# Kernel tuning notes

Measured on AMD Instinct MI355X. Metric: run time of the kernel, lower is better.

Reference implementation:

```python
"""Two layers of a hybrid decoder trunk with three parallel causal token mixers.

Each layer: h = RMSNorm(x); one combined input projection of h is split into
  A) multi-scale retention (RetNet, chunkwise-recurrent form, rotary q/k, per-head GroupNorm),
  B) forgetting attention (FoX: softmax attention with cumulative log-forget-gate bias), swept in 128-query blocks,
  C) multi-scale causal pooling (PoolFormer: trailing means over 2/4/8/16 positions minus identity,
     per-group linear map, per-channel scale),
each branch multiplied by its own SiLU gate path, projected to D_MODEL, merged with per-channel
sigmoid gates computed from h (one gate per branch), then one output projection and a residual add.
A final RMSNorm follows the last layer.

Inputs: x (BATCH, SEQ, D_MODEL) float32 plus per-layer stacked parameters.
Output: (BATCH, SEQ, D_MODEL).
"""
import jax, jax.numpy as jnp
from jax import lax
import numpy as np

D_MODEL = 2048
BATCH = 8
SEQ = 2048
DEPTH = 2

HEAD_DIM = 128
RET_WIDTH = D_MODEL // 2
N_RET_HEADS = RET_WIDTH // HEAD_DIM
FOX_WIDTH = D_MODEL // 2
N_FOX_HEADS = FOX_WIDTH // HEAD_DIM
POOL_WIDTH = D_MODEL // 2
POOL_WINDOWS = (2, 4, 8, 16)
N_POOL_GROUPS = len(POOL_WINDOWS)
POOL_GROUP_DIM = POOL_WIDTH // N_POOL_GROUPS
N_BRANCH = 3
RET_CHUNK = 128
Q_BLOCK = 128
ROPE_THETA = 10000.0
EPS = 1e-6
NEG_INF = -1e30
C_IN = 4 * RET_WIDTH + 4 * FOX_WIDTH + N_FOX_HEADS + 2 * POOL_WIDTH + N_BRANCH * D_MODEL


def rms_norm(x, g):
    xf = x.astype(jnp.float32)
    y = xf * lax.rsqrt(jnp.mean(xf * xf, axis=-1, keepdims=True) + EPS)
    return (y * g.astype(jnp.float32)).astype(x.dtype)


def rotary(t, pos):
    half = t.shape[-1] // 2
    inv = ROPE_THETA ** (-jnp.arange(half, dtype=jnp.float32) / half)
    ang = pos.astype(jnp.float32)[:, None] * inv[None, :]
    cos = jnp.cos(ang)[None, :, None, :]
    sin = jnp.sin(ang)[None, :, None, :]
    t1, t2 = t[..., :half], t[..., half:]
    return jnp.concatenate([t1 * cos - t2 * sin, t1 * sin + t2 * cos], axis=-1)


def retention(q, k, v):
    '''Chunkwise-recurrent multi-scale retention. q,k: (B,S,H,dk), v: (B,S,H,dv), float32.'''
    bsz, s, h, dk = q.shape
    dv = v.shape[-1]
    n = s // RET_CHUNK
    pos = jnp.arange(s)
    q = rotary(q, pos)
    k = rotary(k, pos) * (dk ** -0.5)
    log_g = jnp.log1p(-jnp.exp2(-5.0 - jnp.arange(h, dtype=jnp.float32)))
    idx = jnp.arange(RET_CHUNK, dtype=jnp.float32)
    diff = idx[:, None] - idx[None, :]
    decay = jnp.where(diff >= 0, jnp.exp(log_g[:, None, None] * jnp.maximum(diff, 0.0)), 0.0)
    xi = jnp.exp(log_g[:, None] * (idx + 1.0))[None, :, :, None]
    zeta = jnp.exp(log_g[:, None] * (RET_CHUNK - 1.0 - idx))[None, :, :, None]
    g_chunk = jnp.exp(log_g * RET_CHUNK)[None, :, None, None]

    def chunks(t):
        return t.reshape(bsz, n, RET_CHUNK, h, t.shape[-1]).transpose(1, 0, 3, 2, 4)

    def step(state, qkv):
        qc, kc, vc = qkv
        inner = jnp.einsum('bhqd,bhkd->bhqk', qc, kc) * decay
        out = (jnp.einsum('bhqk,bhkv->bhqv', inner, vc)
               + jnp.einsum('bhqd,bhdv->bhqv', qc, state) * xi)
        state = g_chunk * state + jnp.einsum('bhkd,bhkv->bhdv', kc * zeta, vc)
        return state, out

    state0 = jnp.zeros((bsz, h, dk, dv), jnp.float32)
    _, outs = lax.scan(step, state0, (chunks(q), chunks(k), chunks(v)))
    return outs.transpose(1, 0, 3, 2, 4).reshape(bsz, s, h, dv)


def head_group_norm(y, g):
    mu = jnp.mean(y, axis=-1, keepdims=True)
    var = jnp.mean(jnp.square(y - mu), axis=-1, keepdims=True)
    yn = (y - mu) * lax.rsqrt(var + EPS)
    return yn * g.astype(jnp.float32).reshape(y.shape[-2], y.shape[-1])


def forgetting_attention(q, k, v, f_logit):
    '''FoX attention. q,k,v: (B,S,H,d) float32; f_logit: (B,S,H). Causal, 128-query blocks.'''
    bsz, s, h, d = q.shape
    n = s // Q_BLOCK
    scale = d ** -0.5
    c = jnp.cumsum(jax.nn.log_sigmoid(f_logit), axis=1).transpose(0, 2, 1)
    qh = q.transpose(0, 2, 1, 3)
    kh = k.transpose(0, 2, 1, 3)
    vh = v.transpose(0, 2, 1, 3)
    qb = qh.reshape(bsz, h, n, Q_BLOCK, d).transpose(2, 0, 1, 3, 4)
    cb = c.reshape(bsz, h, n, Q_BLOCK).transpose(2, 0, 1, 3)
    qpos = jnp.arange(s).reshape(n, Q_BLOCK)
    kpos = jnp.arange(s)

    def block(args):
        qi, ci, pi = args
        logits = (jnp.einsum('bhqd,bhkd->bhqk', qi, kh) * scale
                  + ci[..., None] - c[:, :, None, :])
        logits = jnp.where(pi[:, None] >= kpos[None, :], logits, NEG_INF)
        p = jax.nn.softmax(logits, axis=-1)
        return jnp.einsum('bhqk,bhkd->bhqd', p, vh)

    out = lax.map(block, (qb, cb, qpos))
    return out.transpose(1, 0, 3, 2, 4).reshape(bsz, s, h, d)


def pool_mixer(u, w_pool, pool_scale):
    '''Causal multi-scale pooling. u: (B,S,P) float32; w_pool: (G,Dg,Dg); pool_scale: (P,).'''
    bsz, s, p = u.shape
    cs = jnp.cumsum(u, axis=1)
    t = jnp.arange(s, dtype=jnp.float32) + 1.0
    groups = []
    for gi, w in enumerate(POOL_WINDOWS):
        sl = slice(gi * POOL_GROUP_DIM, (gi + 1) * POOL_GROUP_DIM)
        csg = cs[..., sl]
        prev = jnp.pad(csg, ((0, 0), (w, 0), (0, 0)))[:, :s]
        mean = (csg - prev) / jnp.minimum(t, float(w))[None, :, None]
        groups.append(mean - u[..., sl])
    pooled = jnp.stack(groups, axis=2)
    mixed = jnp.einsum('bsgc,gcd->bsgd', pooled, w_pool.astype(jnp.float32)).reshape(bsz, s, p)
    return mixed * pool_scale.astype(jnp.float32)


def hybrid_layer(x, norm_g, w_in, ret_gn_g, fox_b_f, pool_w, pool_scale,
                 w_ret_branch, w_fox_branch, w_pool_branch, w_out):
    bsz, s, _ = x.shape
    h = rms_norm(x, norm_g)
    proj = jnp.matmul(h, w_in).astype(jnp.float32)
    sizes = [RET_WIDTH] * 4 + [FOX_WIDTH] * 4 + [N_FOX_HEADS] + [POOL_WIDTH] * 2 + [D_MODEL] * N_BRANCH
    cuts = np.cumsum(sizes)[:-1].tolist()
    (rq, rk, rv, rz, fq, fk, fv, fz, ff, pu, pz, ga, gb, gc) = jnp.split(proj, cuts, axis=-1)

    hs = (bsz, s, N_RET_HEADS, HEAD_DIM)
    y_ret = retention(rq.reshape(hs), rk.reshape(hs), rv.reshape(hs))
    y_ret = head_group_norm(y_ret, ret_gn_g).reshape(bsz, s, RET_WIDTH) * jax.nn.silu(rz)

    hs = (bsz, s, N_FOX_HEADS, HEAD_DIM)
    f_logit = ff + fox_b_f.astype(jnp.float32)
    y_fox = forgetting_attention(fq.reshape(hs), fk.reshape(hs), fv.reshape(hs), f_logit)
    y_fox = y_fox.reshape(bsz, s, FOX_WIDTH) * jax.nn.silu(fz)

    y_pool = pool_mixer(pu, pool_w, pool_scale) * jax.nn.silu(pz)

    merged = (jax.nn.sigmoid(ga) * jnp.matmul(y_ret, w_ret_branch.astype(jnp.float32))
              + jax.nn.sigmoid(gb) * jnp.matmul(y_fox, w_fox_branch.astype(jnp.float32))
              + jax.nn.sigmoid(gc) * jnp.matmul(y_pool, w_pool_branch.astype(jnp.float32)))
    out = jnp.matmul(merged, w_out.astype(jnp.float32))
    return x + out.astype(x.dtype)


def setup_inputs(seed: int = 0) -> dict:
    key = jax.random.key(seed)
    ks = jax.random.split(key, 13)
    f32 = jnp.float32
    x = jax.random.normal(ks[0], (BATCH, SEQ, D_MODEL), f32)
    norm_g = 1.0 + 0.02 * jax.random.normal(ks[1], (DEPTH, D_MODEL), f32)
    w_in = jax.random.normal(ks[2], (DEPTH, D_MODEL, C_IN), f32) * (D_MODEL ** -0.5)
    ret_gn_g = 1.0 + 0.02 * jax.random.normal(ks[3], (DEPTH, RET_WIDTH), f32)
    fox_b_f = 2.0 + 0.5 * jax.random.normal(ks[4], (DEPTH, N_FOX_HEADS), f32)
    pool_w = jax.random.normal(ks[5], (DEPTH, N_POOL_GROUPS, POOL_GROUP_DIM, POOL_GROUP_DIM), f32) * (POOL_GROUP_DIM ** -0.5)
    pool_scale = 1.0 + 0.02 * jax.random.normal(ks[6], (DEPTH, POOL_WIDTH), f32)
    w_ret_branch = jax.random.normal(ks[7], (DEPTH, RET_WIDTH, D_MODEL), f32) * (RET_WIDTH ** -0.5)
    w_fox_branch = jax.random.normal(ks[8], (DEPTH, FOX_WIDTH, D_MODEL), f32) * (FOX_WIDTH ** -0.5)
    w_pool_branch = jax.random.normal(ks[9], (DEPTH, POOL_WIDTH, D_MODEL), f32) * (POOL_WIDTH ** -0.5)
    w_out = jax.random.normal(ks[10], (DEPTH, D_MODEL, D_MODEL), f32) * (D_MODEL ** -0.5)
    final_g = 1.0 + 0.02 * jax.random.normal(ks[11], (D_MODEL,), f32)
    return {'x': x, 'norm_g': norm_g, 'w_in': w_in, 'ret_gn_g': ret_gn_g, 'fox_b_f': fox_b_f,
            'pool_w': pool_w, 'pool_scale': pool_scale, 'w_ret_branch': w_ret_branch,
            'w_fox_branch': w_fox_branch, 'w_pool_branch': w_pool_branch, 'w_out': w_out,
            'final_g': final_g}


def reference(x, norm_g, w_in, ret_gn_g, fox_b_f, pool_w, pool_scale,
              w_ret_branch, w_fox_branch, w_pool_branch, w_out, final_g):
    for layer in range(DEPTH):
        x = hybrid_layer(x, norm_g[layer], w_in[layer], ret_gn_g[layer], fox_b_f[layer],
                         pool_w[layer], pool_scale[layer], w_ret_branch[layer],
                         w_fox_branch[layer], w_pool_branch[layer], w_out[layer])
    return rms_norm(x, final_g)
```

## Files before the change

kernel.hip:

```cpp
#include <hip/hip_runtime.h>
#include <hip/hip_cooperative_groups.h>
#include <cstdio>
#include <cstdint>
namespace cg = cooperative_groups;
#ifndef PHM
#define PHM 255
#endif
#ifndef PHC2
#define PHC2 7
#endif
#ifndef REPM
#define REPM 0
#endif

#define LAS __attribute__((address_space(3)))
typedef unsigned short bf16_t;
typedef short bf16x8 __attribute__((ext_vector_type(8)));
typedef float f32x4 __attribute__((ext_vector_type(4)));
typedef float f32x16 __attribute__((ext_vector_type(16)));
typedef unsigned u32x4 __attribute__((ext_vector_type(4)));
typedef unsigned u32x2 __attribute__((ext_vector_type(2)));

constexpr int BATCH = 8, SEQ = 2048, DM = 2048, M = BATCH * SEQ, NH = 8, CIN = 16392, NP = 16384, DEPTH = 2;
constexpr int COL_RQ = 0, COL_RK = 1024, COL_RV = 2048, COL_RZ = 3072, COL_FQ = 4096, COL_FK = 5120, COL_FV = 6144, COL_FZ = 7168,
// ... 627 lines not shown
    for (int e = 0; e < 8; ++e) s[e] = 0.f;
#pragma unroll
    for (int j = 0; j < W - 1; ++j) { s[0] += bflo(L[j].x); s[1] += bfhi(L[j].x); s[2] += bflo(L[j].y); s[3] += bfhi(L[j].y); s[4] += bflo(L[j].z); s[5] += bfhi(L[j].z); s[6] += bflo(L[j].w); s[7] += bfhi(L[j].w); }
#pragma unroll
    for (int k = 0; k < 8; ++k) {
        const u32x4 nw = L[k + W - 1];
        s[0] += bflo(nw.x); s[1] += bfhi(nw.x); s[2] += bflo(nw.y); s[3] += bfhi(nw.y); s[4] += bflo(nw.z); s[5] += bfhi(nw.z); s[6] += bflo(nw.w); s[7] += bfhi(nw.w);
        const int n = (t0 + k + 1 < W) ? (t0 + k + 1) : W;
        const float inv = 1.0f / (float)n;
        u32x4 o;
        o.x = pk2(s[0] * inv - bflo(nw.x), s[1] * inv - bfhi(nw.x)); o.y = pk2(s[2] * inv - bflo(nw.y), s[3] * inv - bfhi(nw.y));
        o.z = pk2(s[4] * inv - bflo(nw.z), s[5] * inv - bfhi(nw.z)); o.w = pk2(s[6] * inv - bflo(nw.w), s[7] * inv - bfhi(nw.w));
        *(u32x4*)(PO + (size_t)(r0 + k) * 1024 + col) = o;
        const u32x4 od = L[k];
        s[0] -= bflo(od.x); s[1] -= bfhi(od.x); s[2] -= bflo(od.y); s[3] -= bfhi(od.y); s[4] -= bflo(od.z); s[5] -= bfhi(od.z); s[6] -= bflo(od.w); s[7] -= bfhi(od.w);
    }
}
__device__ __forceinline__ void c1_pooled_unit(const Params& p, int unit) {
    const int tid = tid_l(), lane = tid & 63, w8 = __builtin_amdgcn_readfirstlane(tid >> 6);
    const bf16_t* PROJ = (const bf16_t*)(p.ws + WS_PROJ);
    bf16_t* PO = (bf16_t*)(p.ws + WS_POOLED);
    const int g = w8 & 3, col = g * 256 + (lane & 31) * 8;
    const int strip = (w8 >> 2) * 2 + (lane >> 5);
#pragma unroll 1
    for (int pass = 0; pass < 2; ++pass) {
        const int r0 = unit * 64 + strip * 16 + pass * 8;
        if (g == 0) pooled_rows<2>(PROJ, PO, r0, col);
        else if (g == 1) pooled_rows<4>(PROJ, PO, r0, col);
        else if (g == 2) pooled_rows<8>(PROJ, PO, r0, col);
        else pooled_rows<16>(PROJ, PO, r0, col);
    }
}

__device__ __forceinline__ void c1_cumsum_unit(const Params& p, int b) {
    const int tid = tid_l(), lane = tid & 63, h = tid >> 6;
    const float* lsig = (const float*)(p.ws + WS_LSIG) + ((size_t)b * SEQ + lane) * 8 + h;
    float* cum = (float*)(p.ws + WS_CUM) + (size_t)(b * 8 + h) * SEQ + lane;
    float v[32];
#pragma unroll
    for (int i = 0; i < 32; ++i) v[i] = lsig[(size_t)i * 64 * 8];
    float carry = 0.f;
#pragma unroll
    for (int i = 0; i < 32; ++i) {
        float inc = v[i];
#pragma unroll
        for (int o = 1; o < 64; o <<= 1) { const float t = __shfl_up(inc, o); if (lane >= o) inc += t; }
        inc += carry;
        cum[i * 64] = inc * LOG2E;
        carry = __shfl(inc, 63);
    }
}

__device__ __forceinline__ void phase_c1(LAS unsigned char* lds, int layer) {
    const Params p = loadp(); int G, bx, vcu; geom(G, bx, vcu); layer = launder_s(layer);
    constexpr int NU = 1024 + 1024 + 256 + 8;
    for (int u = vcu; u < NU; u += G) {
        if (u < 1024) c1_chunk_unit<true>(p, lds, layer, u);
        else if (u < 2048) c1_chunk_unit<false>(p, lds, layer, u - 1024);
        else if (u < 2304) c1_pooled_unit(p, u - 2048);
        else c1_cumsum_unit(p, u - 2304);
    }
}

__device__ __forceinline__ void phase_c1b() {
    const Params p = loadp(); int G, bx, vcu; geom(G, bx, vcu);
    const float* ST = (const float*)(p.ws + WS_STATE);
    bf16_t* SC = (bf16_t*)(p.ws + WS_STATEC);
    for (int idx = vcu * NTHREADS + tid_l(); idx < 64 * 4096; idx += G * NTHREADS) {
        const int bh = idx >> 12, e4 = idx & 4095, h = bh & 7;
        const float gch = exp2f(log1pf(-exp2f(-5.0f - (float)h)) * LOG2E * 128.0f);
        const size_t off0 = (size_t)bh * 16 * 16384 + e4 * 4;
        f32x4 sv[15];
#pragma unroll
        for (int c = 0; c < 15; ++c) sv[c] = *(const f32x4*)(ST + off0 + (size_t)c * 16384);
        f32x4 run = (f32x4){0.f, 0.f, 0.f, 0.f};
#pragma unroll
        for (int c = 1; c < 16; ++c) {
            run = run * gch + sv[c - 1];
            u32x2 w; w.x = pk2(run.x, run.y); w.y = pk2(run.z, run.w);
            *(u32x2*)(SC + off0 + (size_t)c * 16384) = w;
        }
    }
}

__device__ __forceinline__ bf16x8 pack8(const f32x16& v, int base) {
    u32x4 w; w.x = pk2(v[base + 0], v[base + 1]); w.y = pk2(v[base + 2], v[base + 3]); w.z = pk2(v[base + 4], v[base + 5]); w.w = pk2(v[base + 6], v[base + 7]);
    return __builtin_bit_cast(bf16x8, w);
}

__device__ __forceinline__ void attn_block(const Params& p, LAS unsigned char* lds, int bh, int qb) {
    const int tid = tid_l(), lane = tid & 63, w = __builtin_amdgcn_readfirstlane(tid >> 6), l31 = lane & 31, hh = lane >> 5;
    const int b = bh >> 3, h = bh & 7;
    const bf16_t* PROJ = (const bf16_t*)(p.ws + WS_PROJ);
    const bf16_t* VTF = (const bf16_t*)(p.ws + WS_VTF) + (size_t)bh * 128 * SEQ;
    const float* cum = (const float*)(p.ws + WS_CUM) + (size_t)bh * SEQ;
    bf16_t* Y = (bf16_t*)(p.ws + WS_Y);
    const size_t rowbase = (size_t)b * SEQ;
    const int qrow = 256 * qb + 32 * w + l31;
    bf16x8 Qf[8];
    { const bf16_t* qp = PROJ + (rowbase + qrow) * NP + COL_FQ + h * 128 + 8 * hh;
#pragma unroll
      for (int ks = 0; ks < 8; ++ks) Qf[ks] = *(const bf16x8*)(qp + 16 * ks); }
    bf16x8 Qone;
    { u32x4 o; o.x = hh ? 0u : 0x3F803F80u; o.y = hh ? 0u : 0x00003F80u; o.z = 0u; o.w = 0u; Qone = __builtin_bit_cast(bf16x8, o); }
    const int ntiles = 4 * (qb + 1), wlast = 4 * qb + (w >> 1);
    const bf16_t* ksrc[2]; const bf16_t* vsrc[2];
#pragma unroll
    for (int i = 0; i < 2; ++i) {
        const int krow = (w + 8 * i) * 4 + (lane >> 4), kch = (lane & 15) ^ (krow & 15);
        ksrc[i] = PROJ + (rowbase + krow) * NP + COL_FK + h * 128 + kch * 8;
        const int vrow = (w + 8 * i) * 8 + (lane >> 3), vch = (lane & 7) ^ ((vrow >> 1) & 7);
        vsrc[i] = VTF + (size_t)vrow * SEQ + vch * 8;
    }
#define ATT_ISSUE(tile, bufoff) do { LAS unsigned char* b_ = lds + (bufoff) + w * 1024; \
        _Pragma("unroll") for (int i_ = 0; i_ < 2; ++i_) { \
            __builtin_amdgcn_global_load_lds((const unsigned*)(ksrc[i_] + (size_t)(tile) * 64 * NP), (LAS unsigned*)(b_ + i_ * 8192), 16, 0, 0); \
            __builtin_amdgcn_global_load_lds((const unsigned*)(vsrc[i_] + (tile) * 64), (LAS unsigned*)(b_ + 16384 + i_ * 8192), 16, 0, 0); } } while (0)
    int kaddr[4], vaddr[4];
#pragma unroll
    for (int q = 0; q < 4; ++q) { kaddr[q] = l31 * 256 + (((2 * q + hh) ^ (l31 & 15)) << 4); vaddr[q] = l31 * 128 + (((2 * q + hh) ^ ((l31 >> 1) & 7)) << 4); }
    f32x16 O0 = {}, O1 = {}, O2 = {}, O3 = {};
    float mrun = -1e30f, lrun = 0.f;
    LAS float* cumL = (LAS float*)(lds + 98304);
    *(LAS f32x4*)(cumL + 4 * tid) = *(const f32x4*)(cum + 4 * tid);
    ATT_ISSUE(ntiles - 1, 0);
    if (ntiles > 1) ATT_ISSUE(ntiles - 2, 32768);
    __syncthreads();
    int bcur = 0, bnext2 = 65536;
    for (int it = 0; it < ntiles; ++it) {
        const int kt = ntiles - 1 - it;
        if (it + 1 < ntiles) asm volatile("s_waitcnt vmcnt(4)" ::: "memory"); else asm volatile("s_waitcnt vmcnt(0)" ::: "memory");
        __builtin_amdgcn_s_barrier(); asm volatile("" ::: "memory");
        if (it + 2 < ntiles) ATT_ISSUE(kt - 2, bnext2);
        LAS unsigned char* buf = lds + bcur;
        if (kt <= wlast) {
            const float cb0 = -cumL[64 * kt + l31], cb1 = -cumL[64 * kt + 32 + l31];
            f32x16 S0 = {}, S1 = {};
#pragma unroll
            for (int ks = 0; ks < 4; ++ks) {
                LAS unsigned char* kp_ = buf + kaddr[ks]; LAS unsigned char* kq_ = buf + (kaddr[ks] ^ 128);
                const bf16x8 A0 = *(const LAS bf16x8*)(kp_);
                const bf16x8 A1 = *(const LAS bf16x8*)(kp_ + 8192);
                const bf16x8 A2 = *(const LAS bf16x8*)(kq_);
                const bf16x8 A3 = *(const LAS bf16x8*)(kq_ + 8192);
                S0 = __builtin_amdgcn_mfma_f32_32x32x16_bf16(A0, Qf[ks], S0, 0, 0, 0);
                S1 = __builtin_amdgcn_mfma_f32_32x32x16_bf16(A1, Qf[ks], S1, 0, 0, 0);
                S0 = __builtin_amdgcn_mfma_f32_32x32x16_bf16(A2, Qf[ks + 4], S0, 0, 0, 0);
                S1 = __builtin_amdgcn_mfma_f32_32x32x16_bf16(A3, Qf[ks + 4], S1, 0, 0, 0);
            }
            {
                const unsigned h0 = f2bf(cb0); const float r0f = cb0 - bflo(h0); const unsigned m0 = f2bf(r0f); const unsigned l0 = f2bf(r0f - bflo(m0));
                const unsigned h1 = f2bf(cb1); const float r1f = cb1 - bflo(h1); const unsigned m1 = f2bf(r1f); const unsigned l1 = f2bf(r1f - bflo(m1));
                u32x4 a0 = {hh ? 0u : (h0 | (m0 << 16)), hh ? 0u : l0, 0u, 0u}, a1 = {hh ? 0u : (h1 | (m1 << 16)), hh ? 0u : l1, 0u, 0u};
                S0 = __builtin_amdgcn_mfma_f32_32x32x16_bf16(__builtin_bit_cast(bf16x8, a0), Qone, S0, 0, 0, 0);
                S1 = __builtin_amdgcn_mfma_f32_32x32x16_bf16(__builtin_bit_cast(bf16x8, a1), Qone, S1, 0, 0, 0);
            }
            if (kt == wlast) {
                const float NEG = -__builtin_inff();
                const int kb = 64 * kt + 4 * hh;
#pragma unroll
                for (int r = 0; r < 16; ++r) { const int key = kb + (r & 3) + 8 * (r >> 2); if (key > qrow) S0[r] = NEG; if (key + 32 > qrow) S1[r] = NEG; }
            }
            float mx = S0[0];
#pragma unroll
            for (int r = 1; r < 16; ++r) mx = fmaxf(mx, S0[r]);
#pragma unroll
            for (int r = 0; r < 16; ++r) mx = fmaxf(mx, S1[r]);
            mx = fmaxf(mx, __shfl_xor(mx, 32));
            if (!__all(mx - mrun < -160.0f)) {
                if (!__all(mx <= mrun)) {
                    const float mnew = fmaxf(mrun, mx);
                    const float alpha = __builtin_amdgcn_exp2f(mrun - mnew);
                    mrun = mnew; lrun *= alpha;
                    O0 = O0 * alpha; O1 = O1 * alpha; O2 = O2 * alpha; O3 = O3 * alpha;
                }
                float ps = 0.f;
#pragma unroll
                for (int r = 0; r < 16; ++r) { S0[r] = __builtin_amdgcn_exp2f(S0[r] - mrun); S1[r] = __builtin_amdgcn_exp2f(S1[r] - mrun); ps += S0[r] + S1[r]; }
                lrun += ps;
                const bf16x8 P00 = pack8(S0, 0), P01 = pack8(S0, 8), P10 = pack8(S1, 0), P11 = pack8(S1, 8);
                LAS unsigned char* vb = buf + 16384;
#define ATT_PVQ(q, PX) do { \
                const bf16x8 V0_ = *(const LAS bf16x8*)(vb + vaddr[q]), V1_ = *(const LAS bf16x8*)(vb + vaddr[q] + 4096), V2_ = *(const LAS bf16x8*)(vb + vaddr[q] + 8192), V3_ = *(const LAS bf16x8*)(vb + vaddr[q] + 12288); \
                O0 = __builtin_amdgcn_mfma_f32_32x32x16_bf16(V0_, PX, O0, 0, 0, 0); O1 = __builtin_amdgcn_mfma_f32_32x32x16_bf16(V1_, PX, O1, 0, 0, 0); \
                O2 = __builtin_amdgcn_mfma_f32_32x32x16_bf16(V2_, PX, O2, 0, 0, 0); O3 = __builtin_amdgcn_mfma_f32_32x32x16_bf16(V3_, PX, O3, 0, 0, 0); } while (0)
                ATT_PVQ(0, P00); ATT_PVQ(1, P01); ATT_PVQ(2, P10); ATT_PVQ(3, P11);
#undef ATT_PVQ
            }
        }
        bnext2 = bcur; bcur = (bcur == 65536) ? 0 : bcur + 32768;
    }
#undef ATT_ISSUE
    const float ltot = lrun + __shfl_xor(lrun, 32);
    const float inv = __builtin_amdgcn_rcpf(ltot);
    const size_t grow = rowbase + qrow;
    const bf16_t* zp = PROJ + grow * NP + COL_FZ + h * 128 + 4 * hh;
    bf16_t* yp = Y + grow * 3072 + 1024 + h * 128 + 4 * hh;
    u32x2 zz[16];
#pragma unroll
    for (int i = 0; i < 16; ++i) zz[i] = *(const u32x2*)(zp + 32 * (i >> 2) + 8 * (i & 3));
    asm volatile("" : "+v"(zz[0]), "+v"(zz[1]), "+v"(zz[2]), "+v"(zz[3]), "+v"(zz[4]), "+v"(zz[5]), "+v"(zz[6]), "+v"(zz[7]));
    asm volatile("" : "+v"(zz[8]), "+v"(zz[9]), "+v"(zz[10]), "+v"(zz[11]), "+v"(zz[12]), "+v"(zz[13]), "+v"(zz[14]), "+v"(zz[15]));
#define ATT_ST(OX, db) do { _Pragma("unroll") for (int g = 0; g < 4; ++g) { const u32x2 z = zz[4 * (db) + g]; u32x2 o; \
        o.x = pk2(OX[4 * g + 0] * inv * bflo(z.x), OX[4 * g + 1] * inv * bfhi(z.x)); o.y = pk2(OX[4 * g + 2] * inv * bflo(z.y), OX[4 * g + 3] * inv * bfhi(z.y)); \
        *(u32x2*)(yp + 32 * (db) + 8 * g) = o; } } while (0)
    ATT_ST(O0, 0); ATT_ST(O1, 1); ATT_ST(O2, 2); ATT_ST(O3, 3);
#undef ATT_ST
    __syncthreads();
}

__device__ __forceinline__ void ret_out_unit(const Params& p, int layer, int unit, int gq) {
    const int lane = tid_l() & 63, l31 = lane & 31, hh = lane >> 5;
    const int bh = unit >> 4, c = unit & 15, b = bh >> 3, h = bh & 7;
    const bf16_t* PROJ = (const bf16_t*)(p.ws + WS_PROJ);
    const bf16_t* VTR = (const bf16_t*)(p.ws + WS_VTR) + (size_t)bh * 128 * SEQ + c * 128;
    const bf16_t* SC = (const bf16_t*)(p.ws + WS_STATEC) + (size_t)unit * 16384;
    bf16_t* Y = (bf16_t*)(p.ws + WS_Y);
    const size_t tok0 = (size_t)b * SEQ + c * 128;
    const int ql = 32 * gq + l31;
    const float lg2 = log1pf(-exp2f(-5.0f - (float)h)) * LOG2E;
    bf16x8 Qf[8];
    { const bf16_t* qp = PROJ + (tok0 + ql) * NP + COL_RQ + h * 128 + 8 * hh;
#pragma unroll
      for (int ks = 0; ks < 8; ++ks) Qf[ks] = *(const bf16x8*)(qp + 16 * ks); }
    f32x16 O0 = {}, O1 = {}, O2 = {}, O3 = {};
#define PIN8(X) asm volatile("" : "+v"(X[0]), "+v"(X[1]), "+v"(X[2]), "+v"(X[3]), "+v"(X[4]), "+v"(X[5]), "+v"(X[6]), "+v"(X[7]))
    if (c > 0) {
        const bf16_t* sp = SC + (size_t)l31 * 128 + 8 * hh;
#pragma unroll
        for (int kh = 0; kh < 2; ++kh) {
            bf16x8 Fa[8], Fb[8];
#pragma unroll
            for (int k4 = 0; k4 < 4; ++k4) { const int ks = 4 * kh + k4;
                Fa[2 * k4] = *(const bf16x8*)(sp + 0 * 4096 + 16 * ks); Fa[2 * k4 + 1] = *(const bf16x8*)(sp + 1 * 4096 + 16 * ks);
                Fb[2 * k4] = *(const bf16x8*)(sp + 2 * 4096 + 16 * ks); Fb[2 * k4 + 1] = *(const bf16x8*)(sp + 3 * 4096 + 16 * ks); }
            PIN8(Fa); PIN8(Fb);
#pragma unroll
            for (int k4 = 0; k4 < 4; ++k4) { const int ks = 4 * kh + k4;
                O0 = __builtin_amdgcn_mfma_f32_32x32x16_bf16(Fa[2 * k4], Qf[ks], O0, 0, 0, 0);
                O1 = __builtin_amdgcn_mfma_f32_32x32x16_bf16(Fa[2 * k4 + 1], Qf[ks], O1, 0, 0, 0);
                O2 = __builtin_amdgcn_mfma_f32_32x32x16_bf16(Fb[2 * k4], Qf[ks], O2, 0, 0, 0);
                O3 = __builtin_amdgcn_mfma_f32_32x32x16_bf16(Fb[2 * k4 + 1], Qf[ks], O3, 0, 0, 0); }
        }
        const float xi = __builtin_amdgcn_exp2f(lg2 * (float)(ql + 1));
        O0 = O0 * xi; O1 = O1 * xi; O2 = O2 * xi; O3 = O3 * xi;
    }
    for (int kb = 0; kb <= gq; ++kb) {
        const bf16_t* kp = PROJ + (tok0 + 32 * kb + l31) * NP + COL_RK + h * 128 + 8 * hh;
        const bf16_t* vp = VTR + (size_t)l31 * SEQ + 32 * kb + 8 * hh;
        bf16x8 Kf[8], Vf[8];
#pragma unroll
        for (int ks = 0; ks < 8; ++ks) Kf[ks] = *(const bf16x8*)(kp + 16 * ks);
#pragma unroll
        for (int db = 0; db < 4; ++db) { Vf[2 * db] = *(const bf16x8*)(vp + (size_t)(32 * db) * SEQ); Vf[2 * db + 1] = *(const bf16x8*)(vp + (size_t)(32 * db) * SEQ + 16); }
        PIN8(Kf);
        f32x16 S = {};
#pragma unroll
        for (int ks = 0; ks < 8; ++ks) S = __builtin_amdgcn_mfma_f32_32x32x16_bf16(Kf[ks], Qf[ks], S, 0, 0, 0);
#pragma unroll
        for (int r = 0; r < 16; ++r) { const int key = 32 * kb + (r & 3) + 8 * (r >> 2) + 4 * hh; const int d = ql - key; S[r] = (d >= 0) ? S[r] * __builtin_amdgcn_exp2f(lg2 * (float)d) : 0.f; }
        const bf16x8 P0 = pack8(S, 0), P1 = pack8(S, 8);
        PIN8(Vf);
        O0 = __builtin_amdgcn_mfma_f32_32x32x16_bf16(Vf[0], P0, O0, 0, 0, 0); O1 = __builtin_amdgcn_mfma_f32_32x32x16_bf16(Vf[2], P0, O1, 0, 0, 0);
        O2 = __builtin_amdgcn_mfma_f32_32x32x16_bf16(Vf[4], P0, O2, 0, 0, 0); O3 = __builtin_amdgcn_mfma_f32_32x32x16_bf16(Vf[6], P0, O3, 0, 0, 0);
        O0 = __builtin_amdgcn_mfma_f32_32x32x16_bf16(Vf[1], P1, O0, 0, 0, 0); O1 = __builtin_amdgcn_mfma_f32_32x32x16_bf16(Vf[3], P1, O1, 0, 0, 0);
        O2 = __builtin_amdgcn_mfma_f32_32x32x16_bf16(Vf[5], P1, O2, 0, 0, 0); O3 = __builtin_amdgcn_mfma_f32_32x32x16_bf16(Vf[7], P1, O3, 0, 0, 0);
    }
#undef PIN8
    float s1 = 0.f;
#pragma unroll
    for (int r = 0; r < 16; ++r) s1 += (O0[r] + O1[r]) + (O2[r] + O3[r]);
    s1 += __shfl_xor(s1, 32);
    const float mean = s1 * (1.0f / 128.0f);
    float s2 = 0.f;
#pragma unroll
    for (int r = 0; r < 16; ++r) { const float a = O0[r] - mean, bq = O1[r] - mean, cq = O2[r] - mean, dq = O3[r] - mean; s2 += (a * a + bq * bq) + (cq * cq + dq * dq); }
    s2 += __shfl_xor(s2, 32);
    const float rstd = 1.0f / sqrtf(s2 * (1.0f / 128.0f) + EPS);
    const float* gn = p.ret_gn_g + (size_t)layer * 1024 + h * 128 + 4 * hh;
    const size_t grow = tok0 + ql;
    const bf16_t* zp = PROJ + grow * NP + COL_RZ + h * 128 + 4 * hh;
    bf16_t* yp = Y + grow * 3072 + h * 128 + 4 * hh;
    u32x2 zz[16];
#pragma unroll
    for (int i = 0; i < 16; ++i) zz[i] = *(const u32x2*)(zp + 32 * (i >> 2) + 8 * (i & 3));
    f32x4 gg[8];
#pragma unroll
    for (int i = 0; i < 8; ++i) gg[i] = *(const f32x4*)(gn + 32 * (i >> 2) + 8 * (i & 3));
    asm volatile("" : "+v"(zz[0]), "+v"(zz[1]), "+v"(zz[2]), "+v"(zz[3]), "+v"(zz[4]), "+v"(zz[5]), "+v"(zz[6]), "+v"(zz[7]));
    asm volatile("" : "+v"(zz[8]), "+v"(zz[9]), "+v"(zz[10]), "+v"(zz[11]), "+v"(zz[12]), "+v"(zz[13]), "+v"(zz[14]), "+v"(zz[15]));
    asm volatile("" : "+v"(gg[0]), "+v"(gg[1]), "+v"(gg[2]), "+v"(gg[3]), "+v"(gg[4]), "+v"(gg[5]), "+v"(gg[6]), "+v"(gg[7]));
#define RET_ST(OX, db, GG) do { _Pragma("unroll") for (int g = 0; g < 4; ++g) { const u32x2 z = zz[4 * (db) + g]; const f32x4 gq_ = GG[4 * ((db) & 1) + g]; u32x2 o; \
        o.x = pk2((OX[4 * g + 0] - mean) * rstd * gq_.x * bflo(z.x), (OX[4 * g + 1] - mean) * rstd * gq_.y * bfhi(z.x)); \
        o.y = pk2((OX[4 * g + 2] - mean) * rstd * gq_.z * bflo(z.y), (OX[4 * g + 3] - mean) * rstd * gq_.w * bfhi(z.y)); \
        *(u32x2*)(yp + 32 * (db) + 8 * g) = o; } } while (0)
    RET_ST(O0, 0, gg); RET_ST(O1, 1, gg);
#pragma unroll
    for (int i = 0; i < 8; ++i) gg[i] = *(const f32x4*)(gn + 64 + 32 * (i >> 2) + 8 * (i & 3));
    asm volatile("" : "+v"(gg[0]), "+v"(gg[1]), "+v"(gg[2]), "+v"(gg[3]), "+v"(gg[4]), "+v"(gg[5]), "+v"(gg[6]), "+v"(gg[7]));
    RET_ST(O2, 2, gg); RET_ST(O3, 3, gg);
#undef RET_ST
}

__device__ __forceinline__ void phase_c2(LAS unsigned char* lds, int layer) {
#if PHC2 & 1
    { const Params p = loadp(); int G, bx, vcu; geom(G, bx, vcu);
      for (int it = vcu; it < 256; it += G) { const int bh = it >> 2, i = it & 3; for (int k2 = 0; k2 < 2; ++k2) attn_block(p, lds, bh, k2 ? i : 7 - i); } }
#endif
#if PHC2 & 2
    { const Params p = loadp(); int G, bx, vcu; geom(G, bx, vcu); const int ly = launder_s(layer);
      const int wave = __builtin_amdgcn_readfirstlane(tid_l() >> 6);
      int rnd = 0;
      for (int it = vcu; it < 512; it += G, ++rnd) ret_out_unit(p, ly, 2 * it + (wave >> 2), (rnd & 1) ? 3 - (wave & 3) : (wave & 3)); }
#endif
    __syncthreads();
#if PHC2 & 4
    { const Params p = loadp(); int G, bx, vcu; geom(G, bx, vcu); const int ly = launder_s(layer);
      SchedPool S{(const bf16_t*)(p.ws + WS_POOLED), (const bf16_t*)(p.ws + WS_WPOOL), G, bx};
      EpiPool E{(const bf16_t*)(p.ws + WS_PROJ), (bf16_t*)(p.ws + WS_Y), p.pool_scale + (size_t)ly * 1024};
      pg8::gemm_phase<EpiPool, SchedPool>(lds, launder_s(256), 1024, 256, S, E); }
#endif
}

__device__ __forceinline__ void phase_final() {
    const Params p = loadp(); int G, bx, vcu; geom(G, bx, vcu);
    const int tid = tid_l(), lane = tid & 63, wave = tid >> 6;
    const int gw = vcu * NWAVES + wave, NGW = G * NWAVES;
    f32x4 gfin[8];
#pragma unroll
    for (int j = 0; j < 8; ++j) gfin[j] = *((const f32x4*)p.final_g + lane + 64 * j);
    f32x4 vn[8];
    if (gw < M) {
#pragma unroll
        for (int j = 0; j < 8; ++j) vn[j] = *((const f32x4*)(p.out + (size_t)gw * DM) + lane + 64 * j);
    }
    for (int m = gw; m < M; m += NGW) {
        f32x4* xr = (f32x4*)(p.out + (size_t)m * DM) + lane;
        f32x4 v[8]; float ss = 0.f;
#pragma unroll
        for (int j = 0; j < 8; ++j) { v[j] = vn[j]; ss += (v[j].x * v[j].x + v[j].y * v[j].y) + (v[j].z * v[j].z + v[j].w * v[j].w); }
        if (m + NGW < M) {
#pragma unroll
            for (int j = 0; j < 8; ++j) vn[j] = *((const f32x4*)(p.out + (size_t)(m + NGW) * DM) + lane + 64 * j);
        }
        const float rstd = 1.0f / sqrtf(wave_sum(ss) * (1.0f / DM) + EPS);
#pragma unroll
        for (int j = 0; j < 8; ++j) xr[64 * j] = v[j] * rstd * gfin[j];
    }
}

__global__ void __launch_bounds__(NTHREADS, 2) hybrid_fwd(Params p_unused) {
    extern __shared__ __attribute__((aligned(16))) unsigned char lds_raw[];
    LAS unsigned char* lds = (LAS unsigned char*)lds_raw;
    cg::grid_group grid = cg::this_grid();
    if (gridDim.y == 0x7fffffffu) grid.sync();
    if (threadIdx.x < 16) ((volatile LAS unsigned*)(lds + LDS_BARST))[threadIdx.x] = 0u;
    __syncthreads();
    (void)xcd_barrier_post((unsigned*)(loadp().ws + WS_BAR), (volatile LAS unsigned*)(lds + LDS_BARST));
#define GSYNC() do { XcdBarrier b_; b_.bar = (unsigned*)(loadp().ws + WS_BAR); b_.x = xb_xcc_id(); b_.st = (volatile LAS unsigned*)(lds + LDS_BARST); xcd_barrier(b_); } while (0)
#pragma unroll 1
    for (int layer = 0; layer < DEPTH; ++layer) {
#if PHM & 1
        phase_a(lds, layer);
#if REPM & 1
        GSYNC(); phase_a(lds, layer);
#endif
#endif
        GSYNC();
#if PHM & 2
        {
            const Params p = loadp(); int G, bx, vcu; geom(G, bx, vcu);
            SchedProj S{(const bf16_t*)(p.ws + WS_H), (const bf16_t*)(p.ws + WS_WIN), DM, DM, 64, 64, G, bx};
            EpiProj E{(bf16_t*)(p.ws + WS_PROJ), (const float*)(p.ws + WS_ROPE)};
            pg8::gemm_phase<EpiProj, SchedProj>(lds, DM, DM, DM, S, E);
        }
#endif
        GSYNC();
#if PHM & 4
        phase_c1(lds, layer);
#if REPM & 4
        GSYNC(); phase_c1(lds, layer);
#endif
#endif
        GSYNC();
#if PHM & 8
        phase_c1b();
#endif
        GSYNC();
#if PHM & 16
        phase_c2(lds, layer);
#if REPM & 16
        GSYNC(); phase_c2(lds, layer);
#endif
#endif
        GSYNC();
#if PHM & 32
        {
            const Params p = loadp(); int G, bx, vcu; geom(G, bx, vcu);
            SchedMerge S{(const bf16_t*)(p.ws + WS_Y), (const bf16_t*)(p.ws + WS_WBR), G, bx};
            EpiMerge E{(const bf16_t*)(p.ws + WS_PROJ), (bf16_t*)(p.ws + WS_H)};
            pg8::gemm_phase<EpiMerge, SchedMerge>(lds, 1024, 3072, 1024, S, E);
        }
#endif
        GSYNC();
#if PHM & 64
        {
            const Params p = loadp(); int G, bx, vcu; geom(G, bx, vcu); const int ly = launder_s(layer);
            SchedPlain S{(const bf16_t*)(p.ws + WS_H), (const bf16_t*)(p.ws + WS_WOUT), DM, DM, 64, 8, G, bx};
            EpiOut E{sel_ptr(p.x, p.out, ly), p.out};
            pg8::gemm_phase<EpiOut, SchedPlain>(lds, DM, DM, DM, S, E);
        }
#endif
        GSYNC();
    }
#if PHM & 128
    phase_final();
#endif
}

extern "C" void kernel_launch(void* const* d_in, const int* in_sizes, int n_in, void* d_out, int out_size, void* d_ws, size_t ws_size, hipStream_t stream) {
    static int grid_blocks = 0;
    if (!grid_blocks) {
        int dev = 0, cus = 0, per_cu = 0;
        hipGetDevice(&dev);
        hipDeviceGetAttribute(&cus, hipDeviceAttributeMultiprocessorCount, dev);
        hipFuncSetAttribute((const void*)hybrid_fwd, hipFuncAttributeMaxDynamicSharedMemorySize, LDS_BYTES);
        hipOccupancyMaxActiveBlocksPerMultiprocessor(&per_cu, (const void*)hybrid_fwd, NTHREADS, LDS_BYTES);
        if (per_cu < 1) per_cu = 1;
        grid_blocks = cus * 1;
        if (ws_size < WS_END) fprintf(stderr, "kernel_launch: workspace too small: %zu < %zu\n", ws_size, (size_t)WS_END);
    }
    Params p{};
    p.x = (const float*)d_in[0]; p.norm_g = (const float*)d_in[1]; p.w_in = (const float*)d_in[2]; p.ret_gn_g = (const float*)d_in[3]; p.fox_b_f = (const float*)d_in[4];
    p.pool_w = (const float*)d_in[5]; p.pool_scale = (const float*)d_in[6]; p.w_ret = (const float*)d_in[7]; p.w_fox = (const float*)d_in[8]; p.w_pool = (const float*)d_in[9];
    p.w_out = (const float*)d_in[10]; p.final_g = (const float*)d_in[11];
    p.out = (float*)d_out; p.ws = (unsigned char*)d_ws;
    (void)hipMemsetAsync((char*)d_ws + WS_BAR, 0, XCD_BAR_WORDS * sizeof(unsigned), stream);
    void* args[] = {&p};
    hipError_t e = hipLaunchCooperativeKernel((const void*)hybrid_fwd, dim3(grid_blocks), dim3(NTHREADS), args, LDS_BYTES, stream);
    if (e != hipSuccess) fprintf(stderr, "cooperative launch failed: %s (grid %d)\n", hipGetErrorString(e), grid_blocks);
}
```

Before: 3.359 ms.

## Restructure retention output phase with LDS double-buffered K/V and block-wide units

Replaces the per-wave retention output units with a block-level loop in which all eight waves share one (batch-head, chunk) unit. K and transposed V tiles are streamed into double-buffered LDS via global_load_lds, so the next unit's loads overlap the current unit's compute. Each wave handles a 32-query slice and half of the value dimension, and GroupNorm statistics are combined across wave pairs through LDS. This removes redundant global K/V reads by waves and hides memory latency, at the cost of extra barriers, more LDS use and uneven causal work across waves.

New measurement: 3.354 ms (median of 3 runs). About the same (-0.2%).

```diff
diff --git a/kernel.hip b/kernel.hip
--- a/kernel.hip
+++ b/kernel.hip
@@ -953,6 +953,97 @@
 #undef RET_ST
 }
 
+__device__ __forceinline__ void ret_out_phase(const Params& p, LAS unsigned char* lds, int layer, int vcu, int G) {
+    const int tid = tid_l(), lane = tid & 63, w = __builtin_amdgcn_readfirstlane(tid >> 6), l31 = lane & 31, hh = lane >> 5;
+    const int gq = w & 3, half = w >> 2;
+    const bf16_t* PROJ = (const bf16_t*)(p.ws + WS_PROJ);
+    bf16_t* Y = (bf16_t*)(p.ws + WS_Y);
+    LAS float* X = (LAS float*)(lds + 131072);
+#define RO_ISSUE(unit_, boff_) do { const int bh_ = (unit_) >> 4, c_ = (unit_) & 15; const size_t t0_ = (size_t)(bh_ >> 3) * SEQ + c_ * 128; \
+        _Pragma("unroll") for (int i_ = 0; i_ < 4; ++i_) { const int pc_ = w + 8 * i_, s_ = pc_ * 64 + lane, row_ = s_ >> 4, ch_ = (s_ & 15) ^ (row_ & 15); \
+            __builtin_amdgcn_global_load_lds((const unsigned*)(PROJ + (t0_ + row_) * NP + COL_RK + (bh_ & 7) * 128 + ch_ * 8), (LAS unsigned*)(lds + (boff_) + pc_ * 1024), 16, 0, 0); \
+            __builtin_amdgcn_global_load_lds((const unsigned*)((const bf16_t*)(p.ws + WS_VTR) + ((size_t)bh_ * 128 + row_) * SEQ + c_ * 128 + ch_ * 8), (LAS unsigned*)(lds + (boff_) + 32768 + pc_ * 1024), 16, 0, 0); } } while (0)
+#define PIN8(X_) asm volatile("" : "+v"(X_[0]), "+v"(X_[1]), "+v"(X_[2]), "+v"(X_[3]), "+v"(X_[4]), "+v"(X_[5]), "+v"(X_[6]), "+v"(X_[7]))
+    int kaddr[8];
+#pragma unroll
+    for (int ks = 0; ks < 8; ++ks) kaddr[ks] = l31 * 256 + (((2 * ks + hh) ^ (l31 & 15)) << 4);
+    int unit = vcu, boff = 0;
+    if (unit < 1024) RO_ISSUE(unit, 0);
+    asm volatile("s_waitcnt vmcnt(0)" ::: "memory");
+    for (; unit < 1024; unit += G) {
+        __builtin_amdgcn_s_barrier(); asm volatile("" ::: "memory");
+        if (unit + G < 1024) RO_ISSUE(unit + G, boff ^ 65536);
+        const int bh = unit >> 4, c = unit & 15, b = bh >> 3, h = bh & 7;
+        const size_t tok0 = (size_t)b * SEQ + c * 128;
+        const int ql = 32 * gq + l31;
+        const float lg2 = log1pf(-exp2f(-5.0f - (float)h)) * LOG2E;
+        bf16x8 Qf[8];
+        { const bf16_t* qp = PROJ + (tok0 + ql) * NP + COL_RQ + h * 128 + 8 * hh;
+#pragma unroll
+          for (int ks = 0; ks < 8; ++ks) Qf[ks] = *(const bf16x8*)(qp + 16 * ks); }
+        f32x16 O0 = {}, O1 = {};
+        if (c > 0) {
+            const bf16_t* sp = (const bf16_t*)(p.ws + WS_STATEC) + (size_t)unit * 16384 + (size_t)(64 * half + l31) * 128 + 8 * hh;
+            bf16x8 Fa[8], Fb[8];
+#pragma unroll
+            for (int ks = 0; ks < 8; ++ks) { Fa[ks] = *(const bf16x8*)(sp + 16 * ks); Fb[ks] = *(const bf16x8*)(sp + 4096 + 16 * ks); }
+            PIN8(Fa); PIN8(Fb);
+#pragma unroll
+            for (int ks = 0; ks < 8; ++ks) { O0 = __builtin_amdgcn_mfma_f32_32x32x16_bf16(Fa[ks], Qf[ks], O0, 0, 0, 0); O1 = __builtin_amdgcn_mfma_f32_32x32x16_bf16(Fb[ks], Qf[ks], O1, 0, 0, 0); }
+            const float xi = __builtin_amdgcn_exp2f(lg2 * (float)(ql + 1));
+            O0 = O0 * xi; O1 = O1 * xi;
+        }
+        LAS unsigned char* kb_ = lds + boff; LAS unsigned char* vb_ = lds + boff + 32768 + (64 * half + l31) * 256;
+        for (int kb = 0; kb <= gq; ++kb) {
+            bf16x8 Kf[8];
+#pragma unroll
+            for (int ks = 0; ks < 8; ++ks) Kf[ks] = *(const LAS bf16x8*)(kb_ + kb * 8192 + kaddr[ks]);
+            bf16x8 Vf[4];
+#pragma unroll
+            for (int q = 0; q < 4; ++q) Vf[q] = *(const LAS bf16x8*)(vb_ + (q >> 1) * 8192 + (((4 * kb + 2 * (q & 1) + hh) ^ (l31 & 15)) << 4));
+            PIN8(Kf);
+            f32x16 S = {};
+#pragma unroll
+            for (int ks = 0; ks < 8; ++ks) S = __builtin_amdgcn_mfma_f32_32x32x16_bf16(Kf[ks], Qf[ks], S, 0, 0, 0);
+#pragma unroll
+            for (int r = 0; r < 16; ++r) { const int key = 32 * kb + (r & 3) + 8 * (r >> 2) + 4 * hh; const int d = ql - key; S[r] = (d >= 0) ? S[r] * __builtin_amdgcn_exp2f(lg2 * (float)d) : 0.f; }
+            const bf16x8 P0 = pack8(S, 0), P1 = pack8(S, 8);
+            asm volatile("" : "+v"(Vf[0]), "+v"(Vf[1]), "+v"(Vf[2]), "+v"(Vf[3]));
+            O0 = __builtin_amdgcn_mfma_f32_32x32x16_bf16(Vf[0], P0, O0, 0, 0, 0); O1 = __builtin_amdgcn_mfma_f32_32x32x16_bf16(Vf[2], P0, O1, 0, 0, 0);
+            O0 = __builtin_amdgcn_mfma_f32_32x32x16_bf16(Vf[1], P1, O0, 0, 0, 0); O1 = __builtin_amdgcn_mfma_f32_32x32x16_bf16(Vf[3], P1, O1, 0, 0, 0);
+        }
+        float s1 = 0.f, s2 = 0.f;
+#pragma unroll
+        for (int r = 0; r < 16; ++r) { s1 += O0[r] + O1[r]; s2 += O0[r] * O0[r] + O1[r] * O1[r]; }
+        s1 += __shfl_xor(s1, 32); s2 += __shfl_xor(s2, 32);
+        if (hh == 0) { X[(w * 32 + l31) * 2] = s1; X[(w * 32 + l31) * 2 + 1] = s2; }
+        const size_t grow = tok0 + ql;
+        const bf16_t* zp = PROJ + grow * NP + COL_RZ + h * 128 + 64 * half + 4 * hh;
+        const float* gn = p.ret_gn_g + (size_t)layer * 1024 + h * 128 + 64 * half + 4 * hh;
+        u32x2 zz[8]; f32x4 gg[8];
+#pragma unroll
+        for (int i = 0; i < 8; ++i) { zz[i] = *(const u32x2*)(zp + 32 * (i >> 2) + 8 * (i & 3)); gg[i] = *(const f32x4*)(gn + 32 * (i >> 2) + 8 * (i & 3)); }
+        asm volatile("s_waitcnt lgkmcnt(0)" ::: "memory");
+        __builtin_amdgcn_s_barrier(); asm volatile("" ::: "memory");
+        const float t1 = s1 + X[((w ^ 4) * 32 + l31) * 2], t2 = s2 + X[((w ^ 4) * 32 + l31) * 2 + 1];
+        const float mean = t1 * (1.0f / 128.0f);
+        const float var = fmaxf(t2 * (1.0f / 128.0f) - mean * mean, 0.f);
+        const float rstd = 1.0f / sqrtf(var + EPS);
+        PIN8(zz); PIN8(gg);
+        bf16_t* yp = Y + grow * 3072 + h * 128 + 64 * half + 4 * hh;
+#define RO_ST(OX, d2) do { _Pragma("unroll") for (int g = 0; g < 4; ++g) { const u32x2 z = zz[4 * (d2) + g]; const f32x4 gq_ = gg[4 * (d2) + g]; u32x2 o; \
+            o.x = pk2((OX[4 * g + 0] - mean) * rstd * gq_.x * bflo(z.x), (OX[4 * g + 1] - mean) * rstd * gq_.y * bfhi(z.x)); \
+            o.y = pk2((OX[4 * g + 2] - mean) * rstd * gq_.z * bflo(z.y), (OX[4 * g + 3] - mean) * rstd * gq_.w * bfhi(z.y)); \
+            *(u32x2*)(yp + 32 * (d2) + 8 * g) = o; } } while (0)
+        RO_ST(O0, 0); RO_ST(O1, 1);
+#undef RO_ST
+        asm volatile("s_waitcnt vmcnt(0)" ::: "memory");
+        boff ^= 65536;
+    }
+#undef RO_ISSUE
+#undef PIN8
+}
+
 __device__ __forceinline__ void phase_c2(LAS unsigned char* lds, int layer) {
 #if PHC2 & 1
     { const Params p = loadp(); int G, bx, vcu; geom(G, bx, vcu);
@@ -960,9 +1051,7 @@
 #endif
 #if PHC2 & 2
     { const Params p = loadp(); int G, bx, vcu; geom(G, bx, vcu); const int ly = launder_s(layer);
-      const int wave = __builtin_amdgcn_readfirstlane(tid_l() >> 6);
-      int rnd = 0;
-      for (int it = vcu; it < 512; it += G, ++rnd) ret_out_unit(p, ly, 2 * it + (wave >> 2), (rnd & 1) ? 3 - (wave & 3) : (wave & 3)); }
+      ret_out_phase(p, lds, ly, vcu, G); }
 #endif
     __syncthreads();
 #if PHC2 & 4
```
